# Kernel tuning notes

Hardware: AMD Instinct MI355X
Metric: run time of the kernel (lower is better)

The kernel has to match this reference:

```python
"""Two layers of a hybrid diffusion / flow-matching backbone over latent tokens with a context prefix.

Inputs:
  x      (BATCH, SEQ, D_MODEL)      noisy latent tokens on a grid (row = t // GRID_W, col = t % GRID_W)
  c      (BATCH, D_MODEL)           per-sample conditioning vector (timestep + pooled condition)
  ctx    (BATCH, CTX_LEN, D_MODEL)  un-noised context tokens (prefix of the same trunk)
  c_ctx  (D_MODEL,)                 learned constant modulation vector for context tokens
  per-layer weights stacked on a leading DEPTH axis.
Output: latent stream (BATCH, SEQ, D_MODEL).

Each layer: sandwich RMSNorm + adaLN modulation around ONE parallel mixer sub-layer whose single
combined input projection feeds four token mixers (short gated conv, multi-head latent attention,
2-D neighbourhood attention, Fourier mixing), each widened with a SiLU gate path, projected to
D_MODEL, merged by per-channel sigmoid gates and passed through one output projection.
"""
import jax, jax.numpy as jnp
from jax import lax
import numpy as np

D_MODEL = 2048
BATCH = 4
SEQ = 2048
DEPTH = 2

GRID_W = 64
CTX_LEN = 256
CONV_W = 1024
CONV_K = 3
MLA_HEADS = 8
MLA_NOPE = 128
MLA_ROPE = 64
MLA_V = 128
Q_LORA = 512
KV_LORA = 256
MLA_W = MLA_HEADS * MLA_V
MLA_SCALE = (MLA_NOPE + MLA_ROPE) ** -0.5
NA_HEADS = 16
NA_HD = 64
NA_W = NA_HEADS * NA_HD
NA_KH = 8
NA_KW = 16
NA_SCALE = NA_HD ** -0.5
FNET_GROUPS = 4
FNET_GW = 256
FNET_W = FNET_GROUPS * FNET_GW

N_BRANCH = 4
Q_BLOCK = 128
ROPE_THETA = 10000.0
EPS = 1e-6
IN_WIDTHS = (KV_LORA + MLA_ROPE, NA_W, NA_W, Q_LORA, NA_W, CONV_W, CONV_W, CONV_W, FNET_W,
             CONV_W, MLA_W, NA_W, FNET_W, N_BRANCH * D_MODEL)
KV_COLS = KV_LORA + MLA_ROPE + 2 * NA_W
N_IN = sum(IN_WIDTHS)


def _split(h, widths):
    offs = np.cumsum(widths)[:-1].tolist()
    return jnp.split(h, offs, axis=-1)


def _rmsnorm(x, g):
    xf = x.astype(jnp.float32)
    y = xf * lax.rsqrt(jnp.mean(xf * xf, axis=-1, keepdims=True) + EPS)
    return (y * g.astype(jnp.float32)).astype(x.dtype)


def _heads(t, h, d):
    return t.reshape(t.shape[0], t.shape[1], h, d)


def _axial_rope(x):
    n = x.shape[1]
    nf = MLA_ROPE // 4
    t = jnp.arange(n, dtype=jnp.int32)
    pos = jnp.stack([t // GRID_W, t % GRID_W], axis=-1).astype(jnp.float32)
    inv = ROPE_THETA ** (-jnp.arange(nf, dtype=jnp.float32) / nf)
    ang = pos[:, :, None] * inv
    cos = jnp.cos(ang)[None, :, None]
    sin = jnp.sin(ang)[None, :, None]
    xr = x.astype(jnp.float32).reshape(x.shape[:-1] + (2, 2, nf))
    a, b = xr[..., 0, :], xr[..., 1, :]
    out = jnp.stack([a * cos - b * sin, a * sin + b * cos], axis=-2)
    return out.reshape(x.shape).astype(x.dtype)


def _dense_attention(q, k, v, scale):
    b, s, h, d = q.shape
    nb = s // Q_BLOCK
    qb = q.reshape(b, nb, Q_BLOCK, h, d).swapaxes(0, 1)

    def one(qi):
        sc = jnp.einsum('bqhd,bkhd->bhqk', qi, k, preferred_element_type=jnp.float32) * scale
        p = jax.nn.softmax(sc, axis=-1).astype(v.dtype)
        return jnp.einsum('bhqk,bkhv->bqhv', p, v)

    out = lax.map(one, qb)
    return out.swapaxes(0, 1).reshape(b, s, h, v.shape[-1])


def _neighbourhood_attention(q, k, v, kc, vc, rpb):
    b, s, h, d = q.shape
    rows = s // GRID_W
    kh = min(NA_KH, rows)
    kw = NA_KW
    qg = q.reshape(b, rows, GRID_W, h, d).swapaxes(0, 1)
    kg = k.reshape(b, rows, GRID_W, h, d)
    vg = v.reshape(b, rows, GRID_W, h, d)
    row_start = jnp.clip(jnp.arange(rows, dtype=jnp.int32) - kh // 2, 0, rows - kh)
    cols = jnp.arange(GRID_W, dtype=jnp.int32)
    col_idx = jnp.clip(cols - kw // 2, 0, GRID_W - kw)[:, None] + jnp.arange(kw, dtype=jnp.int32)
    col_off = col_idx - cols[:, None] + (NA_KW - 1)

    def one(args):
        r, qr = args
        rs = row_start[r]
        kn = lax.dynamic_slice_in_dim(kg, rs, kh, axis=1)[:, :, col_idx]
        vn = lax.dynamic_slice_in_dim(vg, rs, kh, axis=1)[:, :, col_idx]
        row_off = rs + jnp.arange(kh, dtype=jnp.int32) - r + (NA_KH - 1)
        bias = rpb[:, row_off[None, :, None], col_off[:, None, :]].astype(jnp.float32)
        s_nb = jnp.einsum('bchd,bicjhd->bhcij', qr, kn, preferred_element_type=jnp.float32) * NA_SCALE + bias
        s_cx = jnp.einsum('bchd,bkhd->bhck', qr, kc, preferred_element_type=jnp.float32) * NA_SCALE
        logits = jnp.concatenate([s_nb.reshape(b, h, GRID_W, kh * kw), s_cx], axis=-1)
        p = jax.nn.softmax(logits, axis=-1).astype(v.dtype)
        p_nb = p[..., :kh * kw].reshape(b, h, GRID_W, kh, kw)
        p_cx = p[..., kh * kw:]
        return (jnp.einsum('bhcij,bicjhd->bchd', p_nb, vn)
                + jnp.einsum('bhck,bkhd->bchd', p_cx, vc))

    out = lax.map(one, (jnp.arange(rows, dtype=jnp.int32), qg))
    return out.swapaxes(0, 1).reshape(b, s, h * d)


def _short_conv(z, w):
    return lax.conv_general_dilated(z, w.astype(z.dtype)[:, None, :], (1,),
                                    [(CONV_K // 2, CONV_K // 2)],
                                    dimension_numbers=('NWC', 'WIO', 'NWC'),
                                    feature_group_count=z.shape[-1])


def _fourier(v):
    b, n, _ = v.shape
    f = jnp.fft.fft2(v.astype(jnp.float32).reshape(b, n, FNET_GROUPS, FNET_GW), axes=(1, 3), norm='ortho')
    return f.real.reshape(b, n, FNET_W).astype(v.dtype)


def _mla_kv(h, g_kv, w_ukv, rotate):
    b, n, _ = h.shape
    c_kv, k_r = _split(h, (KV_LORA, MLA_ROPE))
    kv = (_rmsnorm(c_kv, g_kv) @ w_ukv).reshape(b, n, MLA_HEADS, MLA_NOPE + MLA_V)
    k_nope, v = _split(kv, (MLA_NOPE, MLA_V))
    k_r = k_r[:, :, None, :]
    if rotate:
        k_r = _axial_rope(k_r)
    k = jnp.concatenate([k_nope, jnp.broadcast_to(k_r, (b, n, MLA_HEADS, MLA_ROPE))], axis=-1)
    return k, v


def _mla_q(h, g_q, w_uq, rotate):
    b, n, _ = h.shape
    q = (_rmsnorm(h, g_q) @ w_uq).reshape(b, n, MLA_HEADS, MLA_NOPE + MLA_ROPE)
    q_nope, q_r = _split(q, (MLA_NOPE, MLA_ROPE))
    if rotate:
        q_r = _axial_rope(q_r)
    return jnp.concatenate([q_nope, q_r], axis=-1)


def _combine(parts, mla_o, na_o, conv_w, w_p_conv, w_p_mla, w_p_na, w_p_fnet, w_out):
    cb, cc, cx, fv, g_cv, g_ml, g_na, g_fn, mg = parts[5:]
    conv_o = cb * _short_conv(cc * cx, conv_w)
    fn_o = _fourier(fv)
    b, n, _ = mg.shape
    gates = jax.nn.sigmoid(mg).reshape(b, n, N_BRANCH, D_MODEL)
    branches = ((conv_o, g_cv, w_p_conv), (mla_o, g_ml, w_p_mla), (na_o, g_na, w_p_na), (fn_o, g_fn, w_p_fnet))
    m = gates[:, :, 0] * ((conv_o * jax.nn.silu(g_cv)) @ w_p_conv)
    for i in range(1, N_BRANCH):
        o, g, w = branches[i]
        m = m + gates[:, :, i] * ((o * jax.nn.silu(g)) @ w)
    return m @ w_out


def _layer(xc, xl, c, c_ctx, g_pre, g_post, w_ada, b_ada, w_in, g_q, g_kv, w_uq, w_ukv,
           conv_w, na_rpb, w_p_conv, w_p_mla, w_p_na, w_p_fnet, w_out, ctx_out):
    shl, scl, gtl = jnp.split(jax.nn.silu(c) @ w_ada + b_ada, 3, axis=-1)
    shc, scc, gtc = jnp.split(jax.nn.silu(c_ctx) @ w_ada + b_ada, 3, axis=-1)
    ul = _rmsnorm(xl, g_pre) * (1 + scl[:, None]) + shl[:, None]
    uc = _rmsnorm(xc, g_pre) * (1 + scc) + shc
    b, s, _ = xl.shape

    pl = _split(ul @ w_in, IN_WIDTHS)
    if ctx_out:
        pc = _split(uc @ w_in, IN_WIDTHS)
    else:
        pc = _split(uc @ w_in[:, :KV_COLS], IN_WIDTHS[:3])

    kc_m, vc_m = _mla_kv(pc[0], g_kv, w_ukv, False)
    kc_n = _heads(pc[1], NA_HEADS, NA_HD)
    vc_n = _heads(pc[2], NA_HEADS, NA_HD)

    kl_m, vl_m = _mla_kv(pl[0], g_kv, w_ukv, True)
    ql_m = _mla_q(pl[3], g_q, w_uq, True)
    mla_l = _dense_attention(ql_m, jnp.concatenate([kc_m, kl_m], axis=1),
                             jnp.concatenate([vc_m, vl_m], axis=1), MLA_SCALE).reshape(b, s, MLA_W)
    na_l = _neighbourhood_attention(_heads(pl[4], NA_HEADS, NA_HD), _heads(pl[1], NA_HEADS, NA_HD),
                                    _heads(pl[2], NA_HEADS, NA_HD), kc_n, vc_n, na_rpb)
    yl = _combine(pl, mla_l, na_l, conv_w, w_p_conv, w_p_mla, w_p_na, w_p_fnet, w_out)
    xl_new = xl + gtl[:, None] * _rmsnorm(yl, g_post)

    if not ctx_out:
        return None, xl_new
    qc_m = _mla_q(pc[3], g_q, w_uq, False)
    mla_c = _dense_attention(qc_m, kc_m, vc_m, MLA_SCALE).reshape(xc.shape[0], xc.shape[1], MLA_W)
    na_c = _dense_attention(_heads(pc[4], NA_HEADS, NA_HD), kc_n, vc_n, NA_SCALE).reshape(xc.shape[0], xc.shape[1], NA_W)
    yc = _combine(pc, mla_c, na_c, conv_w, w_p_conv, w_p_mla, w_p_na, w_p_fnet, w_out)
    xc_new = xc + gtc * _rmsnorm(yc, g_post)
    return xc_new, xl_new


def setup_inputs(seed: int = 0) -> dict:
    key = jax.random.key(seed)
    ks = jax.random.split(key, 20)

    def nrm(k, shape, scale):
        return jax.random.normal(k, shape, jnp.float32) * scale

    return {
        'x': nrm(ks[0], (BATCH, SEQ, D_MODEL), 1.0),
        'c': nrm(ks[1], (BATCH, D_MODEL), 1.0),
        'ctx': nrm(ks[2], (BATCH, CTX_LEN, D_MODEL), 1.0),
        'c_ctx': nrm(ks[3], (D_MODEL,), 1.0),
        'g_pre': 1.0 + nrm(ks[4], (DEPTH, D_MODEL), 0.05),
        'g_post': 1.0 + nrm(ks[5], (DEPTH, D_MODEL), 0.05),
        'w_ada': nrm(ks[6], (DEPTH, D_MODEL, 3 * D_MODEL), 0.5 * D_MODEL ** -0.5),
        'b_ada': nrm(ks[7], (DEPTH, 3 * D_MODEL), 0.02),
        'w_in': nrm(ks[8], (DEPTH, D_MODEL, N_IN), D_MODEL ** -0.5),
        'g_q': 1.0 + nrm(ks[9], (DEPTH, Q_LORA), 0.05),
        'g_kv': 1.0 + nrm(ks[10], (DEPTH, KV_LORA), 0.05),
        'w_uq': nrm(ks[11], (DEPTH, Q_LORA, MLA_HEADS * (MLA_NOPE + MLA_ROPE)), Q_LORA ** -0.5),
        'w_ukv': nrm(ks[12], (DEPTH, KV_LORA, MLA_HEADS * (MLA_NOPE + MLA_V)), KV_LORA ** -0.5),
        'conv_w': nrm(ks[13], (DEPTH, CONV_K, CONV_W), CONV_K ** -0.5),
        'na_rpb': nrm(ks[14], (DEPTH, NA_HEADS, 2 * NA_KH - 1, 2 * NA_KW - 1), 0.1),
        'w_p_conv': nrm(ks[15], (DEPTH, CONV_W, D_MODEL), CONV_W ** -0.5),
        'w_p_mla': nrm(ks[16], (DEPTH, MLA_W, D_MODEL), MLA_W ** -0.5),
        'w_p_na': nrm(ks[17], (DEPTH, NA_W, D_MODEL), NA_W ** -0.5),
        'w_p_fnet': nrm(ks[18], (DEPTH, FNET_W, D_MODEL), FNET_W ** -0.5),
        'w_out': nrm(ks[19], (DEPTH, D_MODEL, D_MODEL), D_MODEL ** -0.5),
    }


def reference(x, c, ctx, c_ctx, g_pre, g_post, w_ada, b_ada, w_in, g_q, g_kv, w_uq, w_ukv,
              conv_w, na_rpb, w_p_conv, w_p_mla, w_p_na, w_p_fnet, w_out):
    xl, xc = x, ctx
    for i in range(DEPTH):
        xc, xl = _layer(xc, xl, c, c_ctx, g_pre[i], g_post[i], w_ada[i], b_ada[i], w_in[i],
                        g_q[i], g_kv[i], w_uq[i], w_ukv[i], conv_w[i], na_rpb[i],
                        w_p_conv[i], w_p_mla[i], w_p_na[i], w_p_fnet[i], w_out[i],
                        i < DEPTH - 1)
    return xl
```

## Files before the change

### kernel.hip

```cpp
#include <hip/hip_runtime.h>
#include <hip/hip_cooperative_groups.h>
#include <cstdio>
#include <cstdint>
namespace cg = cooperative_groups;
#ifndef PROBE_DUP
#define PROBE_DUP -1
#endif

#define GAS __attribute__((address_space(1)))
typedef unsigned short bf16_t;
typedef GAS bf16_t gbf;
typedef GAS float gf32;
typedef GAS unsigned char gu8;
typedef float f32x4 __attribute__((ext_vector_type(4)));
typedef unsigned u32x4 __attribute__((ext_vector_type(4)));
typedef unsigned u32x2 __attribute__((ext_vector_type(2)));

constexpr int DM = 2048, NB = 4, SEQ = 2048, CTXL = 256, DEPTH = 2;
constexpr int NLAT = NB * SEQ, NCTX = NB * CTXL, NROW = NLAT + NCTX;
constexpr int N_IN = 20288, NP = 20480;
constexpr int PP = 12288 + 64;
constexpr int KP2 = DM + 64;
constexpr int KP1 = 1024 + 64;
constexpr int KP4 = 4096 + 64;
// ... 487 lines not shown
        gf32* p = Y + (size_t)(row0 + row) * DM + col; *(GAS f32x4*)p = a; *(GAS f32x4*)(p + 4) = b;
    }
};

struct EpiC2 {
    gbf* KM; gbf* VM; gbf* QM; gbf* GT; gbf* GTC; const gf32* RKV; const gf32* RQ; const gf32* rope; const gf32* SSQ;
    __device__ __forceinline__ void apply(const fg::UnitM& u, int row, int col, f32x4 a, f32x4 b) const {
        if (u.job == 0) {
            const int h = col >> 8, jj = col & 255; float s;
            if (SSQ != nullptr && row >= NLAT) { const f32x4 s0 = *(const GAS f32x4*)(SSQ + (size_t)(row - NLAT) * 8), s1 = *(const GAS f32x4*)(SSQ + (size_t)(row - NLAT) * 8 + 4);
                s = rsqrtf(((s0[0] + s0[1]) + (s0[2] + s0[3]) + (s1[0] + s1[1]) + (s1[2] + s1[3])) * (1.0f / 256.0f) + EPS); }
            else s = RKV[row];
            const size_t hr = hm_row(row, h, 8); gbf* p = (jj < 128) ? KM + hr * 192 + jj : VM + hr * 128 + (jj - 128);
            *(GAS u32x4*)p = pk8(a * s, b * s);
        } else if (u.job == 1) {
            const int h = col / 192, jj = col - h * 192; const float s = RQ[row] * QSCALE;
            a = a * s; b = b * s;
            if (jj >= 128 && row < NLAT) {
                const int t = row & (SEQ - 1), e = jj - 128, pos = (e < 32) ? (t >> 6) : (t & 63), f0 = e & 15; const bool second = (e & 16) != 0;
                const gf32* rp = rope + (pos * 16 + f0) * 2;
                const f32x4 cs0 = *(const GAS f32x4*)rp, cs1 = *(const GAS f32x4*)(rp + 4), cs2 = *(const GAS f32x4*)(rp + 8), cs3 = *(const GAS f32x4*)(rp + 12);
                const float cc[8] = {cs0[0], cs0[2], cs1[0], cs1[2], cs2[0], cs2[2], cs3[0], cs3[2]}, ss[8] = {cs0[1], cs0[3], cs1[1], cs1[3], cs2[1], cs2[3], cs3[1], cs3[3]};
#pragma unroll
                for (int i = 0; i < 4; ++i) { const float ya = __shfl_xor(a[i], 32), yb = __shfl_xor(b[i], 32);
                    a[i] = second ? (ya * ss[i] + a[i] * cc[i]) : (a[i] * cc[i] - ya * ss[i]);
                    b[i] = second ? (yb * ss[4 + i] + b[i] * cc[4 + i]) : (b[i] * cc[4 + i] - yb * ss[4 + i]); }
            }
            *(GAS u32x4*)(QM + hm_row(row, h, 8) * 192 + jj) = pk8(a, b);
        } else {
            const int S_ = (u.job == 2) ? SEQ : CTXL, ld_ = (u.job == 2) ? KP4 : 2 * CTXL; gbf* G_ = (u.job == 2) ? GT : GTC; const int bb = u.z >> 2, g = u.z & 3;
            *(GAS u32x4*)(G_ + (size_t)bb * 1024 * ld_ + (size_t)(g * 256 + (row & 255)) * ld_ + (row >> 8) * S_ + col) = pk8(a, b);
        }
    }
};
struct SchedC2 {
    const gbf* P; const gbf* WukvT; const gbf* WuqT; const gbf* DC; int nq_tiles, n3, G, c;
    __device__ __forceinline__ bool next(int i, fg::UnitM& u) const {
        int L = i * G + c; const int n0 = (NROW / 256) * 8, n1 = nq_tiles * 6, n2 = 16 * 2 * 8;
        if (L < n0) { u.job = 0; u.pm = L >> 3; u.pn = L & 7; u.z = 0; u.lda = PP; u.ldb = 256; u.nt = 4;
            u.A = (const GAS char*)(P + (size_t)u.pm * 256 * PP + C_CKV); u.B = (const GAS char*)(WukvT + (size_t)u.pn * 256 * 256); return true; }
        L -= n0;
        if (L < n1) { u.job = 1; u.pm = L / 6; u.pn = L % 6; u.z = 0; u.lda = PP; u.ldb = 512; u.nt = 8;
            u.A = (const GAS char*)(P + (size_t)u.pm * 256 * PP + C_QL); u.B = (const GAS char*)(WuqT + (size_t)u.pn * 256 * 512); return true; }
        L -= n1;
        if (L < n2) { u.job = 2; u.z = L >> 4; u.pm = (L >> 3) & 1; u.pn = L & 7; u.lda = 256; u.ldb = PP; u.nt = 4;
            u.A = (const GAS char*)(DC + (size_t)u.pm * 256 * 256); u.B = (const GAS char*)(P + ((size_t)(u.z >> 2) * SEQ + (size_t)u.pn * 256) * PP + C_FV + (u.z & 3) * 256); return true; }
        L -= n2;
        if (L < n3) { u.job = 3; u.z = L >> 1; u.pm = L & 1; u.pn = 0; u.lda = 256; u.ldb = PP; u.nt = 4;
            u.A = (const GAS char*)(DC + (size_t)u.pm * 256 * 256); u.B = (const GAS char*)(P + ((size_t)NLAT + (size_t)(u.z >> 2) * CTXL) * PP + C_FV + (u.z & 3) * 256); return true; }
        return false;
    }
};

__device__ __forceinline__ void transpose_item(const gf32* W, int K, int N, gbf* WT, int ldt, const gf32* kscale, bool win_remap, int item, int lane, float* scr) {
    const int nblk = N / 32, kb = item / nblk, nb = item % nblk, k0 = 64 * kb, n0 = 32 * nb;
#pragma unroll 8
    for (int i = 0; i < 32; ++i) { const int kk = 2 * i + (lane >> 5); float v = __builtin_nontemporal_load(W + (size_t)(k0 + kk) * N + n0 + (lane & 31)); if (kscale) v *= kscale[k0 + kk]; scr[kk * 33 + (lane & 31)] = v; }
    __builtin_amdgcn_fence(__ATOMIC_RELEASE, "wavefront"); asm volatile("s_waitcnt lgkmcnt(0)" ::: "memory");
    const int c = lane & 7, nd0 = (win_remap && n0 >= 320) ? n0 + 192 : n0;
#pragma unroll
    for (int j = 0; j < 4; ++j) { const int n = (lane >> 3) + 8 * j; const float* s = scr + (8 * c) * 33 + n;
        u32x4 o; o.x = pk2(s[0 * 33], s[1 * 33]); o.y = pk2(s[2 * 33], s[3 * 33]); o.z = pk2(s[4 * 33], s[5 * 33]); o.w = pk2(s[6 * 33], s[7 * 33]);
        __builtin_nontemporal_store(o, (GAS u32x4*)(WT + (size_t)(nd0 + n) * ldt + k0 + 8 * c)); }
    asm volatile("s_waitcnt lgkmcnt(0)" ::: "memory");
}

__device__ __forceinline__ void phase0(const Params& p, unsigned char* lds, int gid, int G) {
    const int tid = tid_op(), lane = tid & 63, wid = tid >> 6;
    gu8* ws = wsb();
    {
        float* sv = (float*)lds;
        float* part = sv + 5 * 2048;
        bool have = false;
        for (int it = gid; it < 2 * 96; it += G) {
            if (!have) {
                for (int i = tid; i < 5 * 2048; i += NTHREADS) { const float v = (i < 4 * 2048) ? pin(I_C)[i] : pin(I_CCTX)[i - 4 * 2048]; sv[i] = siluf_(v); }
                have = true;
            }
            __syncthreads();
            const int l = it / 96, nb = it % 96;
            const gf32* W = pin(I_WADA) + (size_t)l * DM * 6144 + nb * 64 + lane;
            float a0 = 0.f, a1 = 0.f, a2 = 0.f, a3 = 0.f, a4 = 0.f;
#pragma unroll 8
            for (int k = wid * 256; k < wid * 256 + 256; ++k) {
                const float w = W[(size_t)k * 6144];
                a0 = fmaf(sv[k], w, a0); a1 = fmaf(sv[2048 + k], w, a1); a2 = fmaf(sv[4096 + k], w, a2); a3 = fmaf(sv[6144 + k], w, a3); a4 = fmaf(sv[8192 + k], w, a4);
            }
            part[(wid * 5 + 0) * 64 + lane] = a0; part[(wid * 5 + 1) * 64 + lane] = a1; part[(wid * 5 + 2) * 64 + lane] = a2; part[(wid * 5 + 3) * 64 + lane] = a3; part[(wid * 5 + 4) * 64 + lane] = a4;
            __syncthreads();
            if (tid < 320) {
                const int r = tid / 64, cidx = tid % 64; float s = 0.f;
#pragma unroll
                for (int w = 0; w < 8; ++w) s += part[(w * 5 + r) * 64 + cidx];
                const int n = nb * 64 + cidx;
                ((gf32*)(ws + WS_MOD))[((size_t)l * 5 + r) * 6144 + n] = s + pin(I_BADA)[(size_t)l * 6144 + n];
            }
        }
        __syncthreads();
    }
    {
        const long gt = (long)gid * NTHREADS + tid, NT = (long)G * NTHREADS;
        gf32* rope = (gf32*)(ws + WS_ROPE);
        for (long i = gt; i < 64 * 16; i += NT) { const int pos = (int)(i >> 4), f = (int)(i & 15); const float inv = exp2f(-(float)f * (13.287712379549449f / 16.0f)); const float ang = (float)pos * inv;
            rope[2 * i] = cosf(ang); rope[2 * i + 1] = sinf(ang); }
        gbf* DC = (gbf*)(ws + WS_DC);
        for (long i = gt; i < 512 * 256; i += NT) { const int m = (int)(i >> 8), k = (int)(i & 255); const int jdx = ((m & 255) * k) & 255; const float ang = (float)jdx * (6.283185307179586f / 256.0f);
            DC[i] = (bf16_t)f2bf((m < 256 ? cosf(ang) : sinf(ang)) * 0.0625f); }
        gbf* DN = (gbf*)(ws + WS_DN);
        for (long i = gt; i < (long)2048 * 4096; i += NT) { const int n = (int)(i >> 12), k = (int)(i & 4095); const int jdx = (n * (k & 2047)) & 2047; const float ang = (float)jdx * (6.283185307179586f / 2048.0f);
            DN[(size_t)n * KP4 + k] = (bf16_t)f2bf((k < 2048 ? cosf(ang) : -sinf(ang)) * 0.02209708691207961f); }
        gbf* DNC = (gbf*)(ws + WS_DNC);
        for (long i = gt; i < 256 * 512; i += NT) { const int n = (int)(i >> 9), k = (int)(i & 511); const int jdx = (n * (k & 255)) & 255; const float ang = (float)jdx * (6.283185307179586f / 256.0f);
            DNC[i] = (bf16_t)f2bf((k < 256 ? cosf(ang) : -sinf(ang)) * 0.0625f); }
        for (long i = gt; i < (long)2 * 192 * DM / 8; i += NT) { const int l = (int)(i / (192 * DM / 8)); const long r = i % (192 * DM / 8);
            *(GAS u32x4*)((gbf*)(ws + WS_WIN) + (size_t)l * NP * KP2 + (size_t)(320 + r / (DM / 8)) * KP2 + (r % (DM / 8)) * 8) = (u32x4){0u, 0u, 0u, 0u}; }
    }
    {
        float* scr = (float*)lds + wid * (64 * 33);
        const int gw = gid * NWAVES + wid, NGW = G * NWAVES;
        constexpr int I_IN = 32 * 634, I_KV = 4 * 64, I_Q = 8 * 48, I_P = 16 * 64, I_O = 32 * 64;
        constexpr int PER_L = I_IN + I_KV + I_Q + 4 * I_P + I_O;
        for (int it = gw; it < 2 * PER_L; it += NGW) {
            const int l = it / PER_L; int r = it % PER_L;
            if (r < I_IN) { transpose_item(pin(I_WIN) + (size_t)l * DM * N_IN, DM, N_IN, (gbf*)(ws + WS_WIN) + (size_t)l * NP * KP2, KP2, nullptr, true, r, lane, scr); continue; } r -= I_IN;
            if (r < I_KV) { transpose_item(pin(I_WUKV) + (size_t)l * 256 * 2048, 256, 2048, (gbf*)(ws + WS_WUKV) + (size_t)l * 2048 * 256, 256, pin(I_GKV) + l * 256, false, r, lane, scr); continue; } r -= I_KV;
            if (r < I_Q) { transpose_item(pin(I_WUQ) + (size_t)l * 512 * 1536, 512, 1536, (gbf*)(ws + WS_WUQ) + (size_t)l * 1536 * 512, 512, pin(I_GQ) + l * 512, false, r, lane, scr); continue; } r -= I_Q;
            if (r < 4 * I_P) { const int b = r / I_P; const gf32* W = pin(I_WPC + b) + (size_t)l * 1024 * 2048;
                transpose_item(W, 1024, 2048, (gbf*)(ws + WS_WP) + ((size_t)l * 4 + b) * 2048 * KP1, KP1, nullptr, false, r % I_P, lane, scr); continue; } r -= 4 * I_P;
            transpose_item(pin(I_WOUT) + (size_t)l * 2048 * 2048, 2048, 2048, (gbf*)(ws + WS_WO) + (size_t)l * 2048 * KP2, KP2, nullptr, false, r, lane, scr);
        }
    }
}

__device__ __forceinline__ void u_row(const f32x4 (&v)[8], float rstd, const gf32* gpre, const gf32* mod  , gbf* urow, int lane) {
#pragma unroll
    for (int j = 0; j < 8; ++j) { const int c = 4 * lane + 256 * j;
        const f32x4 g = *(const GAS f32x4*)(gpre + c), sh = *(const GAS f32x4*)(mod + c), sc = *(const GAS f32x4*)(mod + 2048 + c);
        const f32x4 o = v[j] * rstd * g * (sc + 1.0f) + sh;
        *(GAS u32x2*)(urow + c) = pk4(o); }
}
__device__ __forceinline__ void phase_uprep0(const Params& p, int gid, int G) {
    const int tid = tid_op(), lane = tid & 63, gw = gid * NWAVES + (tid >> 6), NGW = G * NWAVES;
    const gf32* mod0 = (const gf32*)(wsb() + WS_MOD);
    gbf* U = (gbf*)(wsb() + WS_U);
    for (int r = gw; r < NROW; r += NGW) {
        const gf32* xr = (r < NLAT) ? pin(I_X) + (size_t)r * DM : pin(I_CTX) + (size_t)(r - NLAT) * DM;
        const int mr = (r < NLAT) ? (r >> 11) : 4;
        f32x4 v[8]; float s = 0.f;
#pragma unroll
        for (int j = 0; j < 8; ++j) { v[j] = *(const GAS f32x4*)(xr + 4 * lane + 256 * j); s += v[j][0] * v[j][0] + v[j][1] * v[j][1] + v[j][2] * v[j][2] + v[j][3] * v[j][3]; }
        const float rstd = rsqrtf(wave_sum(s) * (1.0f / DM) + EPS);
        u_row(v, rstd, pin(I_GPRE), mod0 + (size_t)mr * 6144, U + (size_t)r * KP2, lane);
    }
}
__device__ __forceinline__ void phase_final(const Params& p, int l, int rbeg, int rend, int cu, int ncu) {
    const int tid = tid_op(), lane = tid & 63, gw = rbeg + cu * NWAVES + (tid >> 6), NGW = ncu * NWAVES;
    const gf32* mod = (const gf32*)(wsb() + WS_MOD) + (size_t)l * 5 * 6144;
    const gf32* Y = (const gf32*)(wsb() + WS_Y);
    gf32* XL = (gf32*)(wsb() + WS_XL);
    gbf* U = (gbf*)(wsb() + WS_U);
    const int nrows = rend;
    auto xrow = [&](int r) -> const gf32* { return (l == 0) ? ((r < NLAT) ? pin(I_X) + (size_t)r * DM : pin(I_CTX) + (size_t)(r - NLAT) * DM) : XL + (size_t)r * DM; };
    f32x4 y[8], x[8], yn[8], xn[8];
    if (gw < nrows) { const gf32* yr = Y + (size_t)gw * DM; const gf32* xr = xrow(gw);
#pragma unroll
        for (int j = 0; j < 8; ++j) { y[j] = *(const GAS f32x4*)(yr + 4 * lane + 256 * j); x[j] = *(const GAS f32x4*)(xr + 4 * lane + 256 * j); } }
    for (int r = gw; r < nrows; r += NGW) {
        const int rn = r + NGW;
        if (rn < nrows) { const gf32* yr = Y + (size_t)rn * DM; const gf32* xr = xrow(rn);
#pragma unroll
            for (int j = 0; j < 8; ++j) { yn[j] = *(const GAS f32x4*)(yr + 4 * lane + 256 * j); xn[j] = *(const GAS f32x4*)(xr + 4 * lane + 256 * j); } }
        const int mr = (r < NLAT) ? (r >> 11) : 4;
        gf32* orow = (l == 0) ? XL + (size_t)r * DM : pout() + (size_t)r * DM;
        float s = 0.f;
#pragma unroll
        for (int j = 0; j < 8; ++j) s += y[j][0] * y[j][0] + y[j][1] * y[j][1] + y[j][2] * y[j][2] + y[j][3] * y[j][3];
        const float rstd = rsqrtf(wave_sum(s) * (1.0f / DM) + EPS);
        float s2 = 0.f;
#pragma unroll
        for (int j = 0; j < 8; ++j) { const int c = 4 * lane + 256 * j;
            const f32x4 g = *(const GAS f32x4*)(pin(I_GPOST) + (size_t)l * DM + c), gt = *(const GAS f32x4*)(mod + (size_t)mr * 6144 + 4096 + c);
            const f32x4 o = x[j] + gt * (y[j] * rstd * g);
            *(GAS f32x4*)(orow + c) = o; y[j] = o; s2 += o[0] * o[0] + o[1] * o[1] + o[2] * o[2] + o[3] * o[3]; }
        if (l == 0) {
// ... 224 lines not shown
#pragma unroll
        for (int r = 0; r < 16; ++r) { pA0[r] = 0.f; pA1[r] = -30000.f; } }
    FP_ENDWAIT(0);
    for (int j = 1; j + 1 < NT; j += 2) {
        FP_STEP(pB0, pB1, alB, pA0, pA1, alA, j);
        FP_STEP(pA0, pA1, alA, pB0, pB1, alB, j + 1);
    }
    FP_STEP(pB0, pB1, alB, pA0, pA1, alA, NT - 1);
    FP_FSM(pB0, pB1, alB, varP); __builtin_amdgcn_sched_barrier(0);
    if (actP) { FP_PV(NT - 1); }
    if (hi == 0) wsf[32 + r32] = l_reg;
    wait_barn<0>();
    {
        constexpr int RS = DV + 8, CPR = DV / 8, NCHL = 32 * CPR / 64;
        LAS bf16_t* st = (LAS bf16_t*)(lds + wid * (32 * RS * 2));
        const gbf* Gw = d.G + (size_t)wrow0 * d.ldg + hl * DV; gbf* Ow = d.O + (size_t)wrow0 * d.ldo + hl * DV;
        u32x4 gv[NCHL];
#pragma unroll
        for (int i = 0; i < NCHL; ++i) { const int idx = i * 64 + lane, row = idx / CPR, cc = idx % CPR; gv[i] = *(const GAS u32x4*)(Gw + (size_t)row * d.ldg + cc * 8); }
#pragma unroll
        for (int r = 0; r < 16; ++r) { const float rl = __builtin_amdgcn_rcpf(wsf[32 + crow(r, hi)]);
#pragma unroll
            for (int dd = 0; dd < NCB; ++dd) st[crow(r, hi) * RS + dd * 32 + r32] = (bf16_t)f2bf(o[dd][r] * rl); }
        asm volatile("s_waitcnt lgkmcnt(0)" ::: "memory");
#pragma unroll
        for (int i = 0; i < NCHL; ++i) { const int idx = i * 64 + lane, row = idx / CPR, cc = idx % CPR;
            f32x4 va, vb, ga, gb; unpk8(*(const LAS u32x4*)(st + row * RS + cc * 8), va, vb); unpk8(gv[i], ga, gb);
            *(GAS u32x4*)(Ow + (size_t)row * d.ldo + cc * 8) = pk8(va * ga, vb * gb); }
    }
    asm volatile("s_waitcnt lgkmcnt(0)\n\ts_barrier" ::: "memory");
#undef FP_ROW
#undef FP_ACT
#undef FP_VAR
#undef FP_PSM
#undef FP_FSM
#undef FP_DMAK
#undef FP_DMAV
#undef FP_QKT
#undef FP_PV
#undef FP_RESC
#undef FP_ENDWAIT
#undef FP_STEP
}
}

__device__ __forceinline__ void phase_attn_fast(const Params& p, int l, unsigned char* lds_, int gid, int G) {
    LAS unsigned char* lds = (LAS unsigned char*)lds_;
    gu8* ws = wsb();
    const gbf* P = (const gbf*)(ws + WS_P); const gbf* KM = (const gbf*)(ws + WS_KM); const gbf* VM = (const gbf*)(ws + WS_VM); const gbf* QM = (const gbf*)(ws + WS_QM);
    const gbf* NK = (const gbf*)(ws + WS_NK); const gbf* NV = (const gbf*)(ws + WS_NV); const gbf* NQ = (const gbf*)(ws + WS_NQ);
    gbf* AB = (gbf*)(ws + WS_AB);
    const gf32* rpb = pin(I_RPB) + (size_t)l * 16 * 15 * 31;
    const int vcu = (G % 8 == 0) ? (gid % 8) * (G / 8) + gid / 8 : gid;
    __syncthreads();
    for (int rep = 0; rep < (PROBE_DUP == 50 ? 2 : 1); ++rep)
    for (int u = vcu; u < NB * 8 * 8; u += G) { const int b = u >> 6, h = (u >> 3) & 7, qb = u & 7; const size_t q0 = (size_t)b * SEQ + qb * 256;
        const int lat0 = (b * 8 + h) * SEQ, ctx0 = NB * 8 * SEQ + (b * 8 + h) * CTXL;
        fa::Desc d{QM + (size_t)(lat0 + qb * 256) * 192, 192, KM, 192, VM, 128, ctx0, 4, lat0, 36, P + q0 * PP + C_GML + h * 128, PP, AB + q0 * ABW + 1024 + h * 128, ABW, 0, 0, nullptr, 0, 0};
        fa::unit_pipe<192, 128, 0, 3>(lds, d); }
    const bool upper = gid >= G / 2; const int nac = upper ? gid - G / 2 : gid, nacu = (G % 16 == 0) ? (nac % 8) * (G / 16) + nac / 8 : nac;
    for (int rep = 0; rep < (PROBE_DUP == 51 ? 2 : 1); ++rep)
    for (int u4 = nacu; u4 < NB * 16 * 2; u4 += G / 2) for (int u = u4 * 4 + (upper ? 0 : 3); u < u4 * 4 + (upper ? 3 : 4); ++u) {
        const int b = u >> 7, h0 = ((u >> 5) & 3) * 4, r = u & 31, rs = min(max(r - 4, 0), 24); const size_t q0 = (size_t)b * SEQ + r * 64;
        const int lat0 = (b * 16 + h0) * SEQ, ctx0 = NB * 16 * SEQ + (b * 16 + h0) * CTXL;
        fa::Desc d{NQ + (size_t)(lat0 + r * 64) * 64, 64, NK, 64, NV, 64, lat0 + rs * 64, 8, ctx0, 12, P + q0 * PP + C_GNA + h0 * 64, PP, AB + q0 * ABW + 2048 + h0 * 64, ABW,
                   r, rs, rpb + h0 * 15 * 31, SEQ, CTXL};
        fa::unit_pipe<64, 64, 2, 2, 4>(lds, d); }
    if (l == 0) {
        for (int u = gid - G / 2; u >= 0 && u < NB * 8; u += G) { const int b = u >> 3, h = u & 7; const size_t q0 = (size_t)NLAT + b * CTXL; const int ctx0 = NB * 8 * SEQ + (b * 8 + h) * CTXL;
            fa::Desc d{QM + (size_t)ctx0 * 192, 192, KM, 192, VM, 128, ctx0, 4, 0, 4, P + q0 * PP + C_GML + h * 128, PP, AB + q0 * ABW + 1024 + h * 128, ABW, 0, 0, nullptr, 0, 0};
            fa::unit_pipe<192, 128, 0, 3>(lds, d); }
        for (int u = gid - G / 2 - 32; u >= 0 && u < NB * 16; u += G) { const int b = u >> 4, h = u & 15; const size_t q0 = (size_t)NLAT + b * CTXL; const int ctx0 = NB * 16 * SEQ + (b * 16 + h) * CTXL;
            fa::Desc d{NQ + (size_t)ctx0 * 64, 64, NK, 64, NV, 64, ctx0, 4, 0, 4, P + q0 * PP + C_GNA + h * 64, PP, AB + q0 * ABW + 2048 + h * 64, ABW, 0, 0, nullptr, 0, 0};
            fa::unit_pipe<64, 64, 0, 4>(lds, d); }
    }
    __syncthreads();
}


#define XB_TMO      128
#define XB_XCNT(j)  (256  + 64 * (j))
#define XB_XSUB(j)  (1280 + 64 * (j))
#define XB_XGEN(j)  (2304 + 64 * (j))
#define XB_TOP      3328
#define XB_TOPGEN   3392
#define XCD_BAR_WORDS 3456
#define XB_SPIN_CAP (1u << 18)
__device__ __forceinline__ unsigned xb_ld(unsigned* p)              { return __hip_atomic_load(p, __ATOMIC_RELAXED, __HIP_MEMORY_SCOPE_AGENT); }
__device__ __forceinline__ unsigned xb_add(unsigned* p, unsigned v) { return __hip_atomic_fetch_add(p, v, __ATOMIC_RELAXED, __HIP_MEMORY_SCOPE_AGENT); }
__device__ __forceinline__ unsigned xb_xcc_id() { return (unsigned)__builtin_amdgcn_s_getreg((3 << 11) | 20) & 0xFu; }
#define XB_SPIN(cond, bar) do { unsigned _sp = 0; while (cond) { __builtin_amdgcn_s_sleep(1); \
    if ((++_sp & 255u) == 0u) { if (xb_ld(&(bar)[XB_TMO])) break; if (_sp > XB_SPIN_CAP) { atomicAdd(&(bar)[XB_TMO], 1u); break; } } } } while (0)
struct XcdBarrier { unsigned* bar; unsigned x; volatile LAS unsigned* st; };
__device__ __forceinline__ XcdBarrier xcd_barrier_post(unsigned* bar, volatile LAS unsigned* st) {
    XcdBarrier b; b.bar = bar; b.x = xb_xcc_id(); b.st = st;
    if (threadIdx.x == 0) (void)xb_add(&bar[XB_XCNT(b.x)], 1u);
    return b;
}
__device__ __forceinline__ void xcd_barrier_complete(unsigned* bar, unsigned x, unsigned& nloc, unsigned& nx) {
    const unsigned G = gridDim.x * gridDim.y * gridDim.z;
    unsigned sum, cnt, mine, sp = 0u;
    for (;;) {
        sum = 0u; cnt = 0u; mine = 0u;
#pragma unroll
        for (unsigned j = 0; j < 16; ++j) { const unsigned c = xb_ld(&bar[XB_XCNT(j)]); sum += c; cnt += (c > 0u) ? 1u : 0u; mine = (j == x) ? c : mine; }
        if (sum == G) break;
        __builtin_amdgcn_s_sleep(1);
        if ((++sp & 255u) == 0u) { if (xb_ld(&bar[XB_TMO])) break; if (sp > XB_SPIN_CAP) { atomicAdd(&bar[XB_TMO], 1u); break; } }
    }
    nloc = mine > 0u ? mine : 1u; nx = cnt > 0u ? cnt : 1u;
}
__device__ __forceinline__ void xcd_barrier(const XcdBarrier& b) {
    asm volatile("s_waitcnt vmcnt(0)" ::: "memory");
    __syncthreads();
    if (threadIdx.x == 0) {
        unsigned* bar = b.bar;
        __builtin_amdgcn_s_waitcnt(0);
        unsigned nloc = b.st[0], nx = b.st[1];
        if (nloc == 0u) { xcd_barrier_complete(bar, b.x, nloc, nx); b.st[0] = nloc; b.st[1] = nx; }
        const unsigned old = xb_add(&bar[XB_XSUB(b.x)], 1u);
        const unsigned gen = old / nloc;
        if (old + 1u == (gen + 1u) * nloc) {
            __builtin_amdgcn_fence(__ATOMIC_RELEASE, "agent");
            asm volatile("s_waitcnt vmcnt(0)" ::: "memory");
            const unsigned og = xb_add(&bar[XB_TOP], 1u);
// ... 12 lines not shown
    __syncthreads();
}

#define WSB(off) (wsb() + (off))
__global__ void __launch_bounds__(NTHREADS, 2) fwd_megakernel(Params p) {
    extern __shared__ __attribute__((aligned(16))) unsigned char lds[];
    cg::grid_group grid = cg::this_grid();
    const int gid_ = blockIdx.x, G_ = gridDim.x;
    auto sop = [](int v) { asm volatile("" : "+s"(v)); return v; };
#define gid sop(gid_)
#define G sop(G_)

    { volatile LAS unsigned* st0 = (volatile LAS unsigned*)((LAS unsigned char*)lds + LDS_BYTES - 16); if (threadIdx.x < 4) st0[threadIdx.x] = 0u; __syncthreads(); }
    (void)xcd_barrier_post((unsigned*)(wsb() + WS_BAR), (volatile LAS unsigned*)((LAS unsigned char*)lds + LDS_BYTES - 16));
    if (wsb() == nullptr) grid.sync();
#define GSYNC() xcd_barrier(XcdBarrier{(unsigned*)(wsb() + WS_BAR), xb_xcc_id(), (volatile LAS unsigned*)((LAS unsigned char*)lds + LDS_BYTES - 16)})
    for (int rep = 0; rep < (PROBE_DUP == 0 ? 2 : 1); ++rep) { phase0(p, lds, gid, G); GSYNC(); }

    for (int rep = 0; rep < (PROBE_DUP == 1 ? 2 : 1); ++rep) { phase_uprep0(p, gid, G); GSYNC(); }
    for (int l = 0; l < DEPTH; ++l) {
        const int nq = (l == 0) ? NROW : NLAT;
        for (int rep = 0; rep < ((PROBE_DUP == 2 || PROBE_DUP == 3) ? 2 : 1); ++rep) {
            const gbf* WinT = (const gbf*)WSB(WS_WIN) + (size_t)l * NP * KP2; gbf* U = (gbf*)WSB(WS_U); gbf* P = (gbf*)WSB(WS_P);
            const EpiInProj E{P, 0, (gbf*)WSB(WS_NK), (gbf*)WSB(WS_NV), (gbf*)WSB(WS_NQ), (gbf*)WSB(WS_MG)};
            if (l == 0 && G == 256) {
                __syncthreads();
                { fg::SchedIn0 S{U, WinT, G, gid, 0, 11}; fg::gemm((LAS unsigned char*)lds, KP2, KP2, DM, S, E); }
                __syncthreads();
                GSYNC();
                if (gid < 64) { fg::SchedIn0 S{U, WinT, G, gid, 11, 12}; fg::gemm((LAS unsigned char*)lds, KP2, KP2, DM, S, E); __syncthreads(); }
                else phase_c1(p, l, NROW, gid - 64, G - 64);
                GSYNC();
            } else {
                gemm_run(lds, GemmJob{U, KP2, WinT, KP2, nq, NP, DM}, E, gid, G);
                GSYNC();
                if (l == 0) phase_c1(p, l, NROW, gid, G);
                else if (gid < 40) gemm_run(lds, GemmJob{(const gbf*)WSB(WS_U) + (size_t)NLAT * KP2, KP2, (const gbf*)WSB(WS_WIN) + (size_t)l * NP * KP2, KP2, NCTX, KVC_P, DM},
                                            EpiInProjC1{(gbf*)WSB(WS_P), (gbf*)WSB(WS_NK), (gbf*)WSB(WS_KM), (gf32*)WSB(WS_SSQ)}, gid, 40);
                else phase_c1(p, l, NLAT, gid - 40, G - 40);
                GSYNC();
            }
        }
        for (int rep = 0; rep < (PROBE_DUP == 4 ? 2 : 1); ++rep) {
            __syncthreads();
            { SchedC2 S{(const gbf*)WSB(WS_P), (const gbf*)WSB(WS_WUKV) + (size_t)l * 2048 * 256, (const gbf*)WSB(WS_WUQ) + (size_t)l * 1536 * 512, (const gbf*)WSB(WS_DC), nq / 256, l == 0 ? 32 : 0, G, gid};
              EpiC2 E{(gbf*)WSB(WS_KM), (gbf*)WSB(WS_VM), (gbf*)WSB(WS_QM), (gbf*)WSB(WS_GT), (gbf*)WSB(WS_GTC), (const gf32*)WSB(WS_RKV), (const gf32*)WSB(WS_RQ), (const gf32*)WSB(WS_ROPE), l == 1 ? (const gf32*)WSB(WS_SSQ) : (const gf32*)nullptr};
              fg::gemm_multi((LAS unsigned char*)lds, S, E); }
            __syncthreads();
            GSYNC();
        }
        for (int rep = 0; rep < (PROBE_DUP == 5 ? 2 : 1); ++rep) {
        phase_attn_fast(p, l, lds, gid, G);
        for (int rep2 = 0; rep2 < (PROBE_DUP == 52 ? 2 : 1); ++rep2)
        gemm_fast_z(lds, MapF2{(const gbf*)WSB(WS_DN), (const gbf*)WSB(WS_GT), KP4}, KP4, KP4, 2 * SEQ, SEQ / 256, 4, NB, EpiF2{(gbf*)WSB(WS_AB), (const gbf*)WSB(WS_P), 0, SEQ}, gid < G / 2 ? gid : -1, G / 2);
        if (l == 0) gemm_fast_z(lds, MapF2{(const gbf*)WSB(WS_DNC), (const gbf*)WSB(WS_GTC), 2 * CTXL}, 2 * CTXL, 2 * CTXL, 2 * CTXL, 1, 4, NB, EpiF2{(gbf*)WSB(WS_AB), (const gbf*)WSB(WS_P), NLAT, CTXL}, gid - G / 2 - 96, G);
        GSYNC();
        }
        const gbf* WpT = (const gbf*)WSB(WS_WP) + (size_t)l * 4 * 2048 * KP1; const gbf* WoT = (const gbf*)WSB(WS_WO) + (size_t)l * 2048 * KP2;
        const int NC = G / 8;
        for (int rep = 0; rep < (PROBE_DUP == 6 ? 2 : 1); ++rep) {
          __syncthreads();
          { fg::SchedBranch S{(const gbf*)WSB(WS_AB), WpT, NLAT / 256, DM / 256, G, gid, 0};
            fg::gemm((LAS unsigned char*)lds, ABW, KP1, 1024, S, EpiChain{(gbf*)WSB(WS_MB), (const gbf*)WSB(WS_MG), 0}); }
          __syncthreads();
          GSYNC();
        }
        for (int rep = 0; rep < (PROBE_DUP == 7 ? 2 : 1); ++rep) {
          if (l == 0) {
            __syncthreads();
            if (gid < NC) { fg::SchedBranch S{(const gbf*)WSB(WS_AB), WpT, NCTX / 256, DM / 256, NC, gid, NLAT / 256};
                            fg::gemm((LAS unsigned char*)lds, ABW, KP1, 1024, S, EpiChain{(gbf*)WSB(WS_MB), (const gbf*)WSB(WS_MG), NLAT}); }
            else { fg::Sched<fg::MapPlain> S{fg::MapPlain{(const gbf*)WSB(WS_MB), KP2, WoT, KP2}, NLAT / 256, DM / 256, 1, G - NC, gid - NC};
                   fg::gemm((LAS unsigned char*)lds, KP2, KP2, DM, S, EpiOut{(gf32*)WSB(WS_Y), 0}); }
            __syncthreads();
          } else gemm_run(lds, GemmJob{(const gbf*)WSB(WS_MB), KP2, WoT, KP2, NLAT, DM, DM}, EpiOut{(gf32*)WSB(WS_Y), 0}, gid, G);
          GSYNC();
        }
        for (int rep = 0; rep < (PROBE_DUP == 8 ? 2 : 1); ++rep) {
          if (l == 0) {
            if (gid < NC) gemm_run(lds, GemmJob{(const gbf*)WSB(WS_MB) + (size_t)NLAT * KP2, KP2, WoT, KP2, NCTX, DM, DM}, EpiOut{(gf32*)WSB(WS_Y), NLAT}, gid, NC);
            else phase_final(p, l, 0, NLAT, gid - NC, G - NC);
            GSYNC();
            phase_final(p, l, NLAT, NROW, gid, G);
            GSYNC();
          } else {
            phase_final(p, l, 0, NLAT, gid, G);
            if (rep + 1 < (PROBE_DUP == 8 ? 2 : 1)) GSYNC();
          }
        }
    }
}
#undef gid
#undef G

extern "C" void kernel_launch(void* const* d_in, const int* in_sizes, int n_in, void* d_out, int out_size, void* d_ws, size_t ws_size, hipStream_t stream) {
    static int grid_blocks = 0;
    if (grid_blocks == 0) {
        if (n_in != 20 || out_size != NLAT * DM || ws_size < WS_END) { fprintf(stderr, "kernel_launch: unexpected shapes (n_in %d out %d ws %zu, need ws >= %zu)\n", n_in, out_size, ws_size, (size_t)WS_END); grid_blocks = -1; return; }
        int dev = 0, cus = 0, per_cu = 0;
        hipGetDevice(&dev);
        hipDeviceGetAttribute(&cus, hipDeviceAttributeMultiprocessorCount, dev);
        if (hipFuncSetAttribute((const void*)fwd_megakernel, hipFuncAttributeMaxDynamicSharedMemorySize, LDS_BYTES) != hipSuccess) { fprintf(stderr, "kernel_launch: hipFuncSetAttribute failed\n"); grid_blocks = -1; return; }
        if (hipOccupancyMaxActiveBlocksPerMultiprocessor(&per_cu, (const void*)fwd_megakernel, NTHREADS, LDS_BYTES) != hipSuccess || per_cu < 1) { fprintf(stderr, "kernel_launch: occupancy query failed (%d)\n", per_cu); grid_blocks = -1; return; }
        grid_blocks = cus;
        fprintf(stderr, "kernel_launch: cus %d per_cu %d grid %d\n", cus, per_cu, grid_blocks);
    }
    if (grid_blocks < 0) return;
    if (hipMemsetAsync((char*)d_ws + WS_BAR, 0, 16384, stream) != hipSuccess) { fprintf(stderr, "kernel_launch: hipMemsetAsync of the barrier words failed\n"); return; }
// ... 8 lines not shown
```

Baseline: 2.759 ms.

## Defer layer-1 weight transposes into layer-0 attention phase and software-pipeline transpose loads

When the grid has 256 blocks, phase0 now transposes only the layer-0 weights. The layer-1 weight transposes are handed to 32 blocks during the layer-0 attention phase, and the MLA, neighbourhood-attention and FFT-GEMM work is remapped onto the remaining blocks. The transpose loop is also restructured to prefetch the next item's 32 global loads into registers while the current tile is stored, which hides load latency. The aim is to overlap memory-bound weight preparation with attention compute. The cost is more register pressure, fewer blocks for attention in layer 0, and fragile hand-tuned index mappings that only apply when G equals 256.

```diff
diff --git a/kernel.hip b/kernel.hip
--- a/kernel.hip
+++ b/kernel.hip
@@ -563,17 +563,62 @@
     }
 };
 
-__device__ __forceinline__ void transpose_item(const gf32* W, int K, int N, gbf* WT, int ldt, const gf32* kscale, bool win_remap, int item, int lane, float* scr) {
-    const int nblk = N / 32, kb = item / nblk, nb = item % nblk, k0 = 64 * kb, n0 = 32 * nb;
-#pragma unroll 8
-    for (int i = 0; i < 32; ++i) { const int kk = 2 * i + (lane >> 5); float v = __builtin_nontemporal_load(W + (size_t)(k0 + kk) * N + n0 + (lane & 31)); if (kscale) v *= kscale[k0 + kk]; scr[kk * 33 + (lane & 31)] = v; }
+struct TrItem { const gf32* W; gbf* WT; const gf32* ks; int N, ldt, k0, n0, nd0; };
+constexpr int TR_IN = 32 * 634, TR_KV = 4 * 64, TR_Q = 8 * 48, TR_P = 16 * 64, TR_O = 32 * 64;
+constexpr int TR_PER_L = TR_IN + TR_KV + TR_Q + 4 * TR_P + TR_O;
+__device__ __forceinline__ TrItem tr_decode(int it) {
+    gu8* ws = wsb();
+    const int l = it / TR_PER_L; int r = it % TR_PER_L;
+    const gf32* W; gbf* WT; const gf32* ks = nullptr; int K, N, ldt; bool remap = false;
+    if (r < TR_IN) { W = pin(I_WIN) + (size_t)l * DM * N_IN; K = DM; N = N_IN; WT = (gbf*)(ws + WS_WIN) + (size_t)l * NP * KP2; ldt = KP2; remap = true; }
+    else if ((r -= TR_IN) < TR_KV) { W = pin(I_WUKV) + (size_t)l * 256 * 2048; K = 256; N = 2048; WT = (gbf*)(ws + WS_WUKV) + (size_t)l * 2048 * 256; ldt = 256; ks = pin(I_GKV) + l * 256; }
+    else if ((r -= TR_KV) < TR_Q) { W = pin(I_WUQ) + (size_t)l * 512 * 1536; K = 512; N = 1536; WT = (gbf*)(ws + WS_WUQ) + (size_t)l * 1536 * 512; ldt = 512; ks = pin(I_GQ) + l * 512; }
+    else if ((r -= TR_Q) < 4 * TR_P) { const int b = r / TR_P; r = r % TR_P; W = pin(I_WPC + b) + (size_t)l * 1024 * 2048; K = 1024; N = 2048; WT = (gbf*)(ws + WS_WP) + ((size_t)l * 4 + b) * 2048 * KP1; ldt = KP1; }
+    else { r -= 4 * TR_P; W = pin(I_WOUT) + (size_t)l * 2048 * 2048; K = 2048; N = 2048; WT = (gbf*)(ws + WS_WO) + (size_t)l * 2048 * KP2; ldt = KP2; }
+    (void)K;
+    const int nblk = N / 32, kb = r / nblk, nb = r % nblk, n0 = 32 * nb;
+    return TrItem{W, WT, ks, N, ldt, 64 * kb, n0, (remap && n0 >= 320) ? n0 + 192 : n0};
+}
+__device__ __forceinline__ void tr_load(const TrItem& t, float (&v)[32], int lane) {
+    const gf32* src = t.W + (size_t)(t.k0 + (lane >> 5)) * t.N + t.n0 + (lane & 31);
+#pragma unroll
+    for (int i = 0; i < 32; ++i) v[i] = __builtin_nontemporal_load(src + (size_t)(2 * i) * t.N);
+}
+__device__ __forceinline__ void tr_to_lds(const TrItem& t, const float (&v)[32], int lane, float* scr) {
+    if (t.ks != nullptr) {
+#pragma unroll
+        for (int i = 0; i < 32; ++i) { const int kk = 2 * i + (lane >> 5); scr[kk * 33 + (lane & 31)] = v[i] * t.ks[t.k0 + kk]; }
+    } else {
+#pragma unroll
+        for (int i = 0; i < 32; ++i) { const int kk = 2 * i + (lane >> 5); scr[kk * 33 + (lane & 31)] = v[i]; }
+    }
     __builtin_amdgcn_fence(__ATOMIC_RELEASE, "wavefront"); asm volatile("s_waitcnt lgkmcnt(0)" ::: "memory");
-    const int c = lane & 7, nd0 = (win_remap && n0 >= 320) ? n0 + 192 : n0;
+}
+__device__ __forceinline__ void tr_store(const TrItem& t, int lane, const float* scr) {
+    const int c = lane & 7;
 #pragma unroll
     for (int j = 0; j < 4; ++j) { const int n = (lane >> 3) + 8 * j; const float* s = scr + (8 * c) * 33 + n;
         u32x4 o; o.x = pk2(s[0 * 33], s[1 * 33]); o.y = pk2(s[2 * 33], s[3 * 33]); o.z = pk2(s[4 * 33], s[5 * 33]); o.w = pk2(s[6 * 33], s[7 * 33]);
-        __builtin_nontemporal_store(o, (GAS u32x4*)(WT + (size_t)(nd0 + n) * ldt + k0 + 8 * c)); }
+        __builtin_nontemporal_store(o, (GAS u32x4*)(t.WT + (size_t)(t.nd0 + n) * t.ldt + t.k0 + 8 * c)); }
     asm volatile("s_waitcnt lgkmcnt(0)" ::: "memory");
+}
+__device__ __forceinline__ void weight_transposes(unsigned char* lds, int beg, int end, int gw, int ngw) {
+    const int tid = tid_op(), lane = tid & 63, wid = tid >> 6;
+    float* scr = (float*)lds + wid * (64 * 33);
+    int it = beg + gw;
+    if (it >= end) return;
+    float v[32];
+    TrItem cur = tr_decode(it);
+    tr_load(cur, v, lane);
+    while (true) {
+        tr_to_lds(cur, v, lane, scr);
+        const int nit = it + ngw; const bool more = nit < end;
+        TrItem nx = cur;
+        if (more) { nx = tr_decode(nit); tr_load(nx, v, lane); }
+        tr_store(cur, lane, scr);
+        if (!more) break;
+        cur = nx; it = nit;
+    }
 }
 
 __device__ __forceinline__ void phase0(const Params& p, unsigned char* lds, int gid, int G) {
@@ -626,21 +671,7 @@
         for (long i = gt; i < (long)2 * 192 * DM / 8; i += NT) { const int l = (int)(i / (192 * DM / 8)); const long r = i % (192 * DM / 8);
             *(GAS u32x4*)((gbf*)(ws + WS_WIN) + (size_t)l * NP * KP2 + (size_t)(320 + r / (DM / 8)) * KP2 + (r % (DM / 8)) * 8) = (u32x4){0u, 0u, 0u, 0u}; }
     }
-    {
-        float* scr = (float*)lds + wid * (64 * 33);
-        const int gw = gid * NWAVES + wid, NGW = G * NWAVES;
-        constexpr int I_IN = 32 * 634, I_KV = 4 * 64, I_Q = 8 * 48, I_P = 16 * 64, I_O = 32 * 64;
-        constexpr int PER_L = I_IN + I_KV + I_Q + 4 * I_P + I_O;
-        for (int it = gw; it < 2 * PER_L; it += NGW) {
-            const int l = it / PER_L; int r = it % PER_L;
-            if (r < I_IN) { transpose_item(pin(I_WIN) + (size_t)l * DM * N_IN, DM, N_IN, (gbf*)(ws + WS_WIN) + (size_t)l * NP * KP2, KP2, nullptr, true, r, lane, scr); continue; } r -= I_IN;
-            if (r < I_KV) { transpose_item(pin(I_WUKV) + (size_t)l * 256 * 2048, 256, 2048, (gbf*)(ws + WS_WUKV) + (size_t)l * 2048 * 256, 256, pin(I_GKV) + l * 256, false, r, lane, scr); continue; } r -= I_KV;
-            if (r < I_Q) { transpose_item(pin(I_WUQ) + (size_t)l * 512 * 1536, 512, 1536, (gbf*)(ws + WS_WUQ) + (size_t)l * 1536 * 512, 512, pin(I_GQ) + l * 512, false, r, lane, scr); continue; } r -= I_Q;
-            if (r < 4 * I_P) { const int b = r / I_P; const gf32* W = pin(I_WPC + b) + (size_t)l * 1024 * 2048;
-                transpose_item(W, 1024, 2048, (gbf*)(ws + WS_WP) + ((size_t)l * 4 + b) * 2048 * KP1, KP1, nullptr, false, r % I_P, lane, scr); continue; } r -= 4 * I_P;
-            transpose_item(pin(I_WOUT) + (size_t)l * 2048 * 2048, 2048, 2048, (gbf*)(ws + WS_WO) + (size_t)l * 2048 * KP2, KP2, nullptr, false, r, lane, scr);
-        }
-    }
+    weight_transposes(lds, 0, (G == 256) ? TR_PER_L : 2 * TR_PER_L, gid * NWAVES + wid, G * NWAVES);
 }
 
 __device__ __forceinline__ void u_row(const f32x4 (&v)[8], float rstd, const gf32* gpre, const gf32* mod  , gbf* urow, int lane) {
@@ -971,25 +1002,32 @@
     gbf* AB = (gbf*)(ws + WS_AB);
     const gf32* rpb = pin(I_RPB) + (size_t)l * 16 * 15 * 31;
     const int vcu = (G % 8 == 0) ? (gid % 8) * (G / 8) + gid / 8 : gid;
+    const bool split = (l == 0 && G == 256); const int a = gid - 32;
     __syncthreads();
+    if (split && gid < 32) { weight_transposes(lds_, TR_PER_L, 2 * TR_PER_L, gid * NWAVES + (tid_op() >> 6), 32 * NWAVES); __syncthreads(); return; }
+    const int m_first = split ? (a % 8) * 28 + a / 8 : vcu, m_step = split ? (a < 32 ? 224 + a - m_first : 256) : G;
     for (int rep = 0; rep < (PROBE_DUP == 50 ? 2 : 1); ++rep)
-    for (int u = vcu; u < NB * 8 * 8; u += G) { const int b = u >> 6, h = (u >> 3) & 7, qb = u & 7; const size_t q0 = (size_t)b * SEQ + qb * 256;
+    for (int u = m_first; u < NB * 8 * 8; u += m_step) { const int b = u >> 6, h = (u >> 3) & 7, qb = u & 7; const size_t q0 = (size_t)b * SEQ + qb * 256;
         const int lat0 = (b * 8 + h) * SEQ, ctx0 = NB * 8 * SEQ + (b * 8 + h) * CTXL;
         fa::Desc d{QM + (size_t)(lat0 + qb * 256) * 192, 192, KM, 192, VM, 128, ctx0, 4, lat0, 36, P + q0 * PP + C_GML + h * 128, PP, AB + q0 * ABW + 1024 + h * 128, ABW, 0, 0, nullptr, 0, 0};
         fa::unit_pipe<192, 128, 0, 3>(lds, d); }
     const bool upper = gid >= G / 2; const int nac = upper ? gid - G / 2 : gid, nacu = (G % 16 == 0) ? (nac % 8) * (G / 16) + nac / 8 : nac;
+    const int xc = ((a - 32) % 8) * 16 + (a - 32) / 8;
+    const int n_first = split ? (a < 32 ? 128 : a < 160 ? xc / 2 : 64 + (a - 160)) : nacu, n_step = split ? 128 : G / 2;
+    const int n_lo = split ? (a < 160 ? (xc & 1) * 2 : 0) : (upper ? 0 : 3), n_hi = split ? (a < 160 ? (xc & 1) * 2 + 2 : 4) : (upper ? 3 : 4);
     for (int rep = 0; rep < (PROBE_DUP == 51 ? 2 : 1); ++rep)
-    for (int u4 = nacu; u4 < NB * 16 * 2; u4 += G / 2) for (int u = u4 * 4 + (upper ? 0 : 3); u < u4 * 4 + (upper ? 3 : 4); ++u) {
+    for (int u4 = n_first; u4 < NB * 16 * 2; u4 += n_step) for (int u = u4 * 4 + n_lo; u < u4 * 4 + n_hi; ++u) {
         const int b = u >> 7, h0 = ((u >> 5) & 3) * 4, r = u & 31, rs = min(max(r - 4, 0), 24); const size_t q0 = (size_t)b * SEQ + r * 64;
         const int lat0 = (b * 16 + h0) * SEQ, ctx0 = NB * 16 * SEQ + (b * 16 + h0) * CTXL;
         fa::Desc d{NQ + (size_t)(lat0 + r * 64) * 64, 64, NK, 64, NV, 64, lat0 + rs * 64, 8, ctx0, 12, P + q0 * PP + C_GNA + h0 * 64, PP, AB + q0 * ABW + 2048 + h0 * 64, ABW,
                    r, rs, rpb + h0 * 15 * 31, SEQ, CTXL};
         fa::unit_pipe<64, 64, 2, 2, 4>(lds, d); }
     if (l == 0) {
-        for (int u = gid - G / 2; u >= 0 && u < NB * 8; u += G) { const int b = u >> 3, h = u & 7; const size_t q0 = (size_t)NLAT + b * CTXL; const int ctx0 = NB * 8 * SEQ + (b * 8 + h) * CTXL;
+        const int x0 = split ? 192 : G / 2, x1 = split ? 192 : G / 2 + 32;
+        for (int u = gid - x0; u >= 0 && u < NB * 8; u += G) { const int b = u >> 3, h = u & 7; const size_t q0 = (size_t)NLAT + b * CTXL; const int ctx0 = NB * 8 * SEQ + (b * 8 + h) * CTXL;
             fa::Desc d{QM + (size_t)ctx0 * 192, 192, KM, 192, VM, 128, ctx0, 4, 0, 4, P + q0 * PP + C_GML + h * 128, PP, AB + q0 * ABW + 1024 + h * 128, ABW, 0, 0, nullptr, 0, 0};
             fa::unit_pipe<192, 128, 0, 3>(lds, d); }
-        for (int u = gid - G / 2 - 32; u >= 0 && u < NB * 16; u += G) { const int b = u >> 4, h = u & 15; const size_t q0 = (size_t)NLAT + b * CTXL; const int ctx0 = NB * 16 * SEQ + (b * 16 + h) * CTXL;
+        for (int u = gid - x1; u >= 0 && u < NB * 16; u += G) { const int b = u >> 4, h = u & 15; const size_t q0 = (size_t)NLAT + b * CTXL; const int ctx0 = NB * 16 * SEQ + (b * 16 + h) * CTXL;
             fa::Desc d{NQ + (size_t)ctx0 * 64, 64, NK, 64, NV, 64, ctx0, 4, 0, 4, P + q0 * PP + C_GNA + h * 64, PP, AB + q0 * ABW + 2048 + h * 64, ABW, 0, 0, nullptr, 0, 0};
             fa::unit_pipe<64, 64, 0, 4>(lds, d); }
     }
@@ -1108,8 +1146,8 @@
         for (int rep = 0; rep < (PROBE_DUP == 5 ? 2 : 1); ++rep) {
         phase_attn_fast(p, l, lds, gid, G);
         for (int rep2 = 0; rep2 < (PROBE_DUP == 52 ? 2 : 1); ++rep2)
-        gemm_fast_z(lds, MapF2{(const gbf*)WSB(WS_DN), (const gbf*)WSB(WS_GT), KP4}, KP4, KP4, 2 * SEQ, SEQ / 256, 4, NB, EpiF2{(gbf*)WSB(WS_AB), (const gbf*)WSB(WS_P), 0, SEQ}, gid < G / 2 ? gid : -1, G / 2);
-        if (l == 0) gemm_fast_z(lds, MapF2{(const gbf*)WSB(WS_DNC), (const gbf*)WSB(WS_GTC), 2 * CTXL}, 2 * CTXL, 2 * CTXL, 2 * CTXL, 1, 4, NB, EpiF2{(gbf*)WSB(WS_AB), (const gbf*)WSB(WS_P), NLAT, CTXL}, gid - G / 2 - 96, G);
+        gemm_fast_z(lds, MapF2{(const gbf*)WSB(WS_DN), (const gbf*)WSB(WS_GT), KP4}, KP4, KP4, 2 * SEQ, SEQ / 256, 4, NB, EpiF2{(gbf*)WSB(WS_AB), (const gbf*)WSB(WS_P), 0, SEQ}, (l == 0 && G == 256) ? ((gid >= 64 && gid < 192) ? gid - 64 : -1) : (gid < G / 2 ? gid : -1), G / 2);
+        if (l == 0) gemm_fast_z(lds, MapF2{(const gbf*)WSB(WS_DNC), (const gbf*)WSB(WS_GTC), 2 * CTXL}, 2 * CTXL, 2 * CTXL, 2 * CTXL, 1, 4, NB, EpiF2{(gbf*)WSB(WS_AB), (const gbf*)WSB(WS_P), NLAT, CTXL}, gid - (G == 256 ? 224 : G / 2 + 96), G);
         GSYNC();
         }
         const gbf* WpT = (const gbf*)WSB(WS_WP) + (size_t)l * 4 * 2048 * KP1; const gbf* WoT = (const gbf*)WSB(WS_WO) + (size_t)l * 2048 * KP2;
```

After: 2.753 ms. No clear change (-0.2%).
